# Kernel optimization log

Hardware: AMD Instinct MI355X
Metric: run time of the kernel (lower is better)

The kernel has to match this reference:

```python
"""Hybrid post-norm decoder block (DeepNorm + adaLN conditioning).

Each layer does:
  1) token mixing: parallel RWKV-7 time mixing and chunked GLA linear-attention branches on one
     adaLN-modulated input. A single combined input projection feeds both branches and the merge gates.
     Each branch is projected to D_MODEL, the branches are merged with per-channel sigmoid gates,
     then one output projection is applied.
  2) channel mixing: adaLN-modulated SwiGLU FFN.
Each sub-layer uses x <- LayerNorm(ALPHA * x + gate_c * sublayer(modulate(x, c))).

Inputs:  x (BATCH, SEQ, D_MODEL), c (BATCH, D_MODEL), per-layer weights stacked on a leading DEPTH axis.
Output:  (BATCH, SEQ, D_MODEL).
"""
import jax, jax.numpy as jnp
from jax import lax

D_MODEL = 1024
BATCH = 8
SEQ = 2048
DEPTH = 1

RW_HEAD = 64
RW_HEADS = 8
RW_WIDTH = RW_HEADS * RW_HEAD
DECAY_LORA = 64
AAA_LORA = 64
GATE_LORA = 128
RW_GN_EPS = 64e-5
RW_COLS = 3 * RW_WIDTH + DECAY_LORA + AAA_LORA + GATE_LORA
RW_SPLITS = [RW_WIDTH, 2 * RW_WIDTH, 3 * RW_WIDTH, 3 * RW_WIDTH + DECAY_LORA, 3 * RW_WIDTH + DECAY_LORA + AAA_LORA]

GLA_HEADS = 4
GLA_DK = 64
GLA_DV = 128
GLA_KW = GLA_HEADS * GLA_DK
GLA_VW = GLA_HEADS * GLA_DV
GLA_GATE_LORA = 16
GLA_TAU = 16.0
GLA_CHUNK = 64
GLA_NORM_EPS = 1e-5
GLA_COLS = 2 * GLA_KW + 2 * GLA_VW + GLA_GATE_LORA
GLA_SPLITS = [GLA_KW, 2 * GLA_KW, 2 * GLA_KW + GLA_VW, 2 * GLA_KW + 2 * GLA_VW]

N_IN = RW_COLS + GLA_COLS + 2 * D_MODEL

D_FF = ((-(-8 * D_MODEL // 3)) + 255) // 256 * 256

ALPHA = (2.0 * DEPTH) ** 0.25
BETA = (8.0 * DEPTH) ** -0.25
LN_EPS = 1e-5


def _layer_norm(x, eps):
    x32 = x.astype(jnp.float32)
    mu = jnp.mean(x32, -1, keepdims=True)
    var = jnp.mean(jnp.square(x32 - mu), -1, keepdims=True)
    return (x32 - mu) * lax.rsqrt(var + eps)


def _token_shift(p, mu):
    p_prev = jnp.pad(p, ((0, 0), (1, 0), (0, 0)))[:, :-1, :]
    return p + mu * (p_prev - p)


def _rwkv7_branch(p, mu, w0, w2, a0, a2, g2, k_k, k_a, r_k, gn_g, gn_b):
    B, T, _ = p.shape
    H, N = RW_HEADS, RW_HEAD
    f32 = jnp.float32
    p = _token_shift(p, mu)
    r, k, v, wd, ad, gd = jnp.split(p, RW_SPLITS, axis=-1)
    w = -jax.nn.softplus(-(w0 + jnp.tanh(wd) @ w2).astype(f32)) - 0.5
    decay = jnp.exp(-jnp.exp(w))
    a = jax.nn.sigmoid((a0 + ad @ a2).astype(f32))
    g = jax.nn.sigmoid(gd) @ g2
    kk = (k * k_k).astype(f32).reshape(B, T, H, N)
    kk = kk / jnp.maximum(jnp.sqrt(jnp.sum(kk * kk, -1, keepdims=True)), 1e-12)
    k = k.astype(f32) * (1.0 + (a - 1.0) * k_a.astype(f32))
    heads = lambda t: t.astype(f32).reshape(B, T, H, N)
    rh, kh, vh, wh, ah = heads(r), heads(k), heads(v), heads(decay), heads(a)
    bh = kk * ah

    def step(S, inp):
        r_t, w_t, k_t, v_t, kk_t, b_t = inp
        sa = jnp.einsum('bhvk,bhk->bhv', S, -kk_t)
        S = S * w_t[:, :, None, :] + sa[..., None] * b_t[:, :, None, :] + v_t[..., None] * k_t[:, :, None, :]
        return S, jnp.einsum('bhvk,bhk->bhv', S, r_t)

    xs = tuple(jnp.swapaxes(t, 0, 1) for t in (rh, wh, kh, vh, kk, bh))
    _, y = lax.scan(step, jnp.zeros((B, H, N, N), f32), xs)
    y = jnp.swapaxes(y, 0, 1)
    y = _layer_norm(y, RW_GN_EPS).reshape(B, T, RW_WIDTH) * gn_g.astype(f32) + gn_b.astype(f32)
    bonus = jnp.sum(rh * kh * r_k.astype(f32), -1, keepdims=True) * vh
    out = (y + bonus.reshape(B, T, RW_WIDTH)) * g.astype(f32)
    return out.astype(p.dtype)


def _gla_branch(p, a2, a_b, norm_g):
    B, T, _ = p.shape
    H, DK, DV, C = GLA_HEADS, GLA_DK, GLA_DV, GLA_CHUNK
    NC = T // C
    f32 = jnp.float32
    q, k, v, gg, ad = jnp.split(p, GLA_SPLITS, axis=-1)
    log_a = jax.nn.log_sigmoid((ad @ a2 + a_b).astype(f32)) / GLA_TAU

    def chunks(t, d):
        return t.astype(f32).reshape(B, NC, C, H, d).transpose(0, 3, 1, 2, 4)

    qc = chunks(q, DK) * (DK ** -0.5)
    kc, vc, lc = chunks(k, DK), chunks(v, DV), chunks(log_a, DK)
    b = jnp.cumsum(lc, axis=3)
    q_s = qc * jnp.exp(b)
    k_s = kc * jnp.exp(-b)
    causal = jnp.tril(jnp.ones((C, C), dtype=bool))
    att = jnp.where(causal, jnp.einsum('bhncd,bhnsd->bhncs', q_s, k_s), 0.0)
    o_intra = jnp.einsum('bhncs,bhnsv->bhncv', att, vc)
    b_last = b[:, :, :, -1:, :]
    chunk_kv = jnp.einsum('bhncd,bhncv->bhndv', kc * jnp.exp(b_last - b), vc)
    chunk_decay = jnp.exp(b_last[:, :, :, 0, :])

    def step(S, inp):
        dec, kv = inp
        return dec[..., None] * S + kv, S

    _, S_prev = lax.scan(step, jnp.zeros((B, H, DK, DV), f32),
                         (jnp.moveaxis(chunk_decay, 2, 0), jnp.moveaxis(chunk_kv, 2, 0)))
    S_prev = jnp.moveaxis(S_prev, 0, 2)
    o = o_intra + jnp.einsum('bhncd,bhndv->bhncv', q_s, S_prev)
    o = o.transpose(0, 2, 3, 1, 4).reshape(B, T, H, DV)
    o = o * lax.rsqrt(jnp.mean(o * o, -1, keepdims=True) + GLA_NORM_EPS) * norm_g.astype(f32)
    o = o.reshape(B, T, GLA_VW) * jax.nn.silu(gg.astype(f32))
    return o.astype(p.dtype)


def setup_inputs(seed: int = 0) -> dict:
    key = jax.random.key(seed)
    ks = jax.random.split(key, 32)
    L, D = DEPTH, D_MODEL
    nrm = lambda k, shape, s: jax.random.normal(k, shape, jnp.float32) * s
    rw_w0 = jnp.broadcast_to(jnp.linspace(-6.0, -1.0, RW_WIDTH, dtype=jnp.float32), (L, RW_WIDTH)) + nrm(ks[6], (L, RW_WIDTH), 0.1)
    return {
        "x": nrm(ks[0], (BATCH, SEQ, D), 1.0),
        "c": nrm(ks[1], (BATCH, D), 1.0),
        "w_ada": nrm(ks[2], (L, D, 6 * D), 0.5 * D ** -0.5),
        "b_ada": nrm(ks[3], (L, 6 * D), 0.02),
        "w_in": nrm(ks[4], (L, D, N_IN), D ** -0.5),
        "mu_rw": jax.random.uniform(ks[5], (L, RW_COLS), jnp.float32),
        "rw_w0": rw_w0,
        "rw_w2": nrm(ks[7], (L, DECAY_LORA, RW_WIDTH), 0.1 * DECAY_LORA ** -0.5),
        "rw_a0": nrm(ks[8], (L, RW_WIDTH), 0.1),
        "rw_a2": nrm(ks[9], (L, AAA_LORA, RW_WIDTH), 0.5 * AAA_LORA ** -0.5),
        "rw_g2": nrm(ks[10], (L, GATE_LORA, RW_WIDTH), GATE_LORA ** -0.5),
        "rw_k_k": 0.85 + nrm(ks[11], (L, RW_WIDTH), 0.02),
        "rw_k_a": 1.0 + nrm(ks[12], (L, RW_WIDTH), 0.02),
        "rw_r_k": nrm(ks[13], (L, RW_HEADS, RW_HEAD), 0.1),
        "rw_gn_g": 1.0 + nrm(ks[14], (L, RW_WIDTH), 0.05),
        "rw_gn_b": nrm(ks[15], (L, RW_WIDTH), 0.02),
        "gla_a2": nrm(ks[16], (L, GLA_GATE_LORA, GLA_KW), GLA_GATE_LORA ** -0.5),
        "gla_a_b": nrm(ks[17], (L, GLA_KW), 0.1),
        "gla_norm_g": 1.0 + nrm(ks[18], (L, GLA_DV), 0.05),
        "w_rw_branch": nrm(ks[19], (L, RW_WIDTH, D), BETA * RW_WIDTH ** -0.5),
        "w_gla_branch": nrm(ks[20], (L, GLA_VW, D), BETA * GLA_VW ** -0.5),
        "w_mix_out": nrm(ks[21], (L, D, D), BETA * D ** -0.5),
        "ln1_g": 1.0 + nrm(ks[22], (L, D), 0.05),
        "ln1_b": nrm(ks[23], (L, D), 0.02),
        "w_ffn_in": nrm(ks[24], (L, D, 2 * D_FF), D ** -0.5),
        "w_ffn_out": nrm(ks[25], (L, D_FF, D), BETA * D_FF ** -0.5),
        "ln2_g": 1.0 + nrm(ks[26], (L, D), 0.05),
        "ln2_b": nrm(ks[27], (L, D), 0.02),
    }


def reference(x, c, w_ada, b_ada, w_in, mu_rw, rw_w0, rw_w2, rw_a0, rw_a2, rw_g2, rw_k_k, rw_k_a,
              rw_r_k, rw_gn_g, rw_gn_b, gla_a2, gla_a_b, gla_norm_g, w_rw_branch, w_gla_branch,
              w_mix_out, ln1_g, ln1_b, w_ffn_in, w_ffn_out, ln2_g, ln2_b):
    for l in range(DEPTH):
        mod = (jax.nn.silu(c) @ w_ada[l] + b_ada[l])[:, None, :]
        shift1, scale1, gate1, shift2, scale2, gate2 = jnp.split(mod, 6, axis=-1)

        u = x * (1.0 + scale1) + shift1
        proj = u @ w_in[l]
        p_rw, p_gla, p_gate = jnp.split(proj, [RW_COLS, RW_COLS + GLA_COLS], axis=-1)
        gate_rw, gate_gla = jnp.split(p_gate, 2, axis=-1)
        o_rw = _rwkv7_branch(p_rw, mu_rw[l], rw_w0[l], rw_w2[l], rw_a0[l], rw_a2[l], rw_g2[l],
                             rw_k_k[l], rw_k_a[l], rw_r_k[l], rw_gn_g[l], rw_gn_b[l])
        o_gla = _gla_branch(p_gla, gla_a2[l], gla_a_b[l], gla_norm_g[l])
        merged = (jax.nn.sigmoid(gate_rw) * (o_rw @ w_rw_branch[l])
                  + jax.nn.sigmoid(gate_gla) * (o_gla @ w_gla_branch[l]))
        mix = merged @ w_mix_out[l]
        x = (_layer_norm(ALPHA * x + gate1 * mix, LN_EPS) * ln1_g[l] + ln1_b[l]).astype(x.dtype)

        u2 = x * (1.0 + scale2) + shift2
        h_gate, h_up = jnp.split(u2 @ w_ffn_in[l], 2, axis=-1)
        ffn = (jax.nn.silu(h_gate) * h_up) @ w_ffn_out[l]
        x = (_layer_norm(ALPHA * x + gate2 * ffn, LN_EPS) * ln2_g[l] + ln2_b[l]).astype(x.dtype)
    return x
```

## Files before the change

### kernel.hip

```cpp
#include <hip/hip_runtime.h>
#include <hip/hip_cooperative_groups.h>
#include <cstdio>
#include <cstdint>
namespace cg = cooperative_groups;
namespace pg8 {
#define PG8_LAS __attribute__((address_space(3)))
typedef unsigned short bf16_t;
typedef short bf16x8 __attribute__((ext_vector_type(8)));
typedef float f32x4 __attribute__((ext_vector_type(4)));
typedef unsigned u32x4 __attribute__((ext_vector_type(4)));
constexpr int BM = 256, BK = 64, HALF = 128, HTB = HALF * BK * 2  , STAGE_BYTES = 8 * HTB, NXCD = 8, WGM = 8;

__host__ __device__ __forceinline__ int lds_byte(int r, int c) { const int st = (r >> 4) * 2 + (c >> 5), rr = r & 15, cc = c & 31, ob = rr * 64 + cc * 2; return st * 1024 + (ob ^ (((ob >> 9) & 1) << 5)); }
__host__ __device__ __forceinline__ void stage_rc(int b, int& R, int& C) { const int st = b / 1024, sb = b % 1024, swz = sb ^ (((sb >> 9) & 1) << 5); R = (st >> 1) * 16 + swz / 64; C = (st & 1) * 32 + (swz % 64) / 2; }
__host__ __device__ __forceinline__ int perm32(int rho) { const int n = rho >> 4, i = rho & 15; return 8 * (i >> 2) + 4 * n + (i & 3); }

struct Unit { int pm, pn, part; };
struct Gemm { const bf16_t* A; const bf16_t* Bt; int M, N, K; const bf16_t* A2; int bpart; };

struct StaticOrder {
    int nM, nN, nwg, G, c;
    __host__ __device__ void init(int M, int N, int G_, int c_) { nM = M / BM; nN = N / BM; nwg = nM * nN; G = G_; c = c_; }
    __host__ __device__ bool next(int i, Unit& u) const {
        const long L = (long)i * G + c; if (L >= nwg) return false;
// ... 7 lines not shown

struct TwoPartOrder {
    StaticOrder S;
    __host__ __device__ void init(int M, int N, int G_, int c_) { S.init(M, N, G_, c_); }
    __host__ __device__ bool next(int i, Unit& u) const { if (!S.next(i >> 1, u)) return false; u.part = i & 1; return true; }
    __device__ __forceinline__ void a_ready(const Unit&) const {}
    __device__ __forceinline__ void done(const Unit&) const {}
};
__device__ __forceinline__ unsigned cvt_pk_bf16(float lo, float hi) { unsigned r; asm volatile("v_cvt_pk_bf16_f32 %0, %1, %2" : "=v"(r) : "v"(lo), "v"(hi)); return r; }
typedef float f32x2 __attribute__((ext_vector_type(2)));
template <class Epi, class Sched, bool ALIGN_EPI = false, bool SP2 = false>
__device__ __forceinline__ void gemm_phase(PG8_LAS unsigned char* lds, const Gemm g, const Sched& S, const Epi& E) {
    const int tid = threadIdx.x, wid = __builtin_amdgcn_readfirstlane(tid >> 6), lane = tid & 63, wr = wid >> 2, wc = wid & 3, fr = lane & 15, fq = lane >> 4;
    const int K = g.K, nt = K / BK;
    unsigned voffA[2], voffB[2];
#pragma unroll
    for (int i = 0; i < 2; ++i) { int R, C; stage_rc(tid * 16 + i * 8192, R, C); const int Rb = Epi::PERM ? ((R & ~31) + perm32(R & 31)) : R;
        voffA[i] = (unsigned)(R * K + C) * 2u; voffB[i] = (unsigned)(Rb * K + C) * 2u; }
    const size_t kstep = (size_t)(BK * 2);
    const size_t hstep = (size_t)HALF * K * 2;
    const size_t tstep = 2 * hstep;
    const unsigned ldsw = (unsigned)wid * 1024u;
    const int aoff = lds_byte(wr * 64 + fr, fq * 8), boff = lds_byte(wc * 32 + fr, fq * 8);
#define PG8_SA(b, h) (((b) * 2 + (h)) * HTB)
#define PG8_SB(b, h) ((4 + (b) * 2 + (h)) * HTB)
#define PG8_STAGE(bufoff, gbase, voff) do { _Pragma("unroll") for (int _i = 0; _i < 2; ++_i) \
        __builtin_amdgcn_global_load_lds((const unsigned*)((const char*)(gbase) + (voff)[_i]), (PG8_LAS unsigned*)(lds + (bufoff) + ldsw + _i * 8192), 16, 0, 0); } while (0)
#define PG8_LDA(dst, b, h) do { _Pragma("unroll") for (int m = 0; m < 4; ++m) _Pragma("unroll") for (int k = 0; k < 2; ++k) dst[m][k] = *(const PG8_LAS bf16x8*)(lds + PG8_SA(b, h) + aoff + m * 2048 + k * 1024); } while (0)
#define PG8_LDB(dst, b, h) do { _Pragma("unroll") for (int n = 0; n < 2; ++n) _Pragma("unroll") for (int k = 0; k < 2; ++k) dst[n][k] = *(const PG8_LAS bf16x8*)(lds + PG8_SB(b, h) + boff + n * 2048 + k * 1024); } while (0)
#define PG8_MMA(ai, bj, At, Bt) do { __builtin_amdgcn_s_setprio(1); _Pragma("unroll") for (int m = 0; m < 4; ++m) _Pragma("unroll") for (int n = 0; n < 2; ++n) _Pragma("unroll") for (int k = 0; k < 2; ++k) \
        acc[ai][bj][m][n] = __builtin_amdgcn_mfma_f32_16x16x32_bf16(Bt[n][k], At[m][k], acc[ai][bj][m][n], 0, 0, 0); __builtin_amdgcn_s_setprio(0); } while (0)
#define PG8_WAIT_V(n) asm volatile("s_waitcnt vmcnt(" #n ")" ::: "memory")
#define PG8_WAIT_L(n) asm volatile("s_waitcnt lgkmcnt(" #n ")" ::: "memory")
#define PG8_BAR __builtin_amdgcn_s_barrier()
#define PG8_SCHED __builtin_amdgcn_sched_barrier(0)
    Unit cur, nxt; int ui = 0;
    if (!S.next(0, cur)) return;
    f32x4 acc[2][2][4][2];
#pragma unroll
    for (int a = 0; a < 2; ++a)
#pragma unroll
        for (int b = 0; b < 2; ++b)
#pragma unroll
            for (int m = 0; m < 4; ++m)
#pragma unroll
                for (int n = 0; n < 2; ++n) acc[a][b][m][n] = (f32x4){0.f, 0.f, 0.f, 0.f};
    bf16x8 At[4][2], B0[2][2], B1[2][2];
    const char* cA = (const char*)(cur.part ? g.A2 : g.A) + (size_t)cur.pm * tstep; const char* cB = (const char*)g.Bt + (size_t)(cur.pn + cur.part * g.bpart) * tstep;
    S.a_ready(cur);
    if constexpr (SP2) {
        PG8_STAGE(PG8_SB(0, 0), cB, voffB); PG8_STAGE(PG8_SB(0, 1), cB + hstep, voffB); PG8_STAGE(PG8_SA(0, 0), cA, voffA); PG8_STAGE(PG8_SA(0, 1), cA + hstep, voffA);
        if (wr == 1) PG8_BAR;
        PG8_WAIT_V(2); PG8_BAR;
        PG8_STAGE(PG8_SB(1, 0), cB + kstep, voffB); PG8_STAGE(PG8_SA(1, 0), cA + kstep, voffA); PG8_STAGE(PG8_SB(1, 1), cB + hstep + kstep, voffB);
        PG8_WAIT_V(6); PG8_BAR;
    } else {
        PG8_STAGE(PG8_SB(0, 0), cB, voffB); PG8_STAGE(PG8_SA(0, 0), cA, voffA); PG8_STAGE(PG8_SB(0, 1), cB + hstep, voffB); PG8_STAGE(PG8_SA(0, 1), cA + hstep, voffA);
        if (wr == 1) PG8_BAR;
        PG8_WAIT_V(4); PG8_BAR;
        PG8_STAGE(PG8_SB(1, 0), cB + kstep, voffB); PG8_STAGE(PG8_SA(1, 0), cA + kstep, voffA); PG8_STAGE(PG8_SB(1, 1), cB + hstep + kstep, voffB);
        PG8_WAIT_V(6); PG8_BAR;
    }
    for (;;) {
        const bool has_next = S.next(ui + 1, nxt);
        const char* nA = has_next ? (const char*)(nxt.part ? g.A2 : g.A) + (size_t)nxt.pm * tstep : cA; const char* nB = has_next ? (const char*)g.Bt + (size_t)(nxt.pn + nxt.part * g.bpart) * tstep : cB;
        for (int t = 0; t < nt; t += 2) {
            const bool last = (t == nt - 2);
            const char* a1 = cA + (size_t)(t + 1) * kstep;
            const char* a2 = last ? nA : cA + (size_t)(t + 2) * kstep; const char* b2 = last ? nB : cB + (size_t)(t + 2) * kstep;
            const char* a3 = a2 + kstep; const char* b3 = b2 + kstep;
            if (last && has_next) S.a_ready(nxt);
            if constexpr (SP2) {
            PG8_LDB(B0, 0, 0); PG8_LDB(B1, 0, 1); PG8_SCHED; PG8_LDA(At, 0, 0); PG8_STAGE(PG8_SA(1, 1), a1 + hstep, voffA);
            PG8_WAIT_V(8); PG8_WAIT_L(0); PG8_BAR; PG8_MMA(0, 0, At, B0); PG8_MMA(0, 1, At, B1); PG8_BAR; PG8_SCHED;
            PG8_LDA(At, 0, 1); PG8_STAGE(PG8_SB(0, 0), b2, voffB); PG8_STAGE(PG8_SB(0, 1), b2 + hstep, voffB); PG8_STAGE(PG8_SA(0, 0), a2, voffA);
            PG8_WAIT_V(8); PG8_WAIT_L(0); PG8_BAR; PG8_MMA(1, 0, At, B0); PG8_MMA(1, 1, At, B1); PG8_BAR; PG8_SCHED;
            PG8_LDB(B0, 1, 0); PG8_LDB(B1, 1, 1); PG8_SCHED; PG8_LDA(At, 1, 0); PG8_STAGE(PG8_SA(0, 1), a2 + hstep, voffA);
            PG8_WAIT_V(8); PG8_WAIT_L(0); PG8_BAR; PG8_MMA(0, 0, At, B0); PG8_MMA(0, 1, At, B1); PG8_BAR; PG8_SCHED;
            PG8_LDA(At, 1, 1); PG8_STAGE(PG8_SB(1, 0), b3, voffB); PG8_STAGE(PG8_SB(1, 1), b3 + hstep, voffB); PG8_STAGE(PG8_SA(1, 0), a3, voffA);
            PG8_WAIT_V(8); PG8_WAIT_L(0); PG8_BAR; PG8_MMA(1, 0, At, B0); PG8_MMA(1, 1, At, B1); PG8_BAR; PG8_SCHED;
            } else {
            PG8_LDB(B0, 0, 0); PG8_SCHED; PG8_LDA(At, 0, 0); PG8_STAGE(PG8_SA(1, 1), a1 + hstep, voffA);
            PG8_WAIT_L(8); PG8_BAR; PG8_WAIT_L(0); PG8_MMA(0, 0, At, B0); PG8_BAR; PG8_SCHED;
            PG8_LDB(B1, 0, 1); PG8_STAGE(PG8_SB(0, 0), b2, voffB);
            PG8_BAR; PG8_WAIT_L(0); PG8_MMA(0, 1, At, B1); PG8_BAR;
            PG8_LDA(At, 0, 1); PG8_STAGE(PG8_SA(0, 0), a2, voffA);
            PG8_BAR; PG8_WAIT_L(0); PG8_MMA(1, 0, At, B0); PG8_BAR; PG8_SCHED;
            PG8_STAGE(PG8_SB(0, 1), b2 + hstep, voffB);
            PG8_WAIT_V(6); PG8_BAR; PG8_MMA(1, 1, At, B1); PG8_BAR;
            PG8_LDB(B0, 1, 0); PG8_SCHED; PG8_LDA(At, 1, 0); PG8_STAGE(PG8_SA(0, 1), a2 + hstep, voffA);
            PG8_WAIT_L(8); PG8_BAR; PG8_WAIT_L(0); PG8_MMA(0, 0, At, B0); PG8_BAR; PG8_SCHED;
            PG8_LDB(B1, 1, 1); PG8_STAGE(PG8_SB(1, 0), b3, voffB);
            PG8_BAR; PG8_WAIT_L(0); PG8_MMA(0, 1, At, B1); PG8_BAR;
            PG8_LDA(At, 1, 1); PG8_STAGE(PG8_SA(1, 0), a3, voffA);
            PG8_BAR; PG8_WAIT_L(0); PG8_MMA(1, 0, At, B0); PG8_BAR; PG8_SCHED;
            PG8_STAGE(PG8_SB(1, 1), b3 + hstep, voffB);
            PG8_WAIT_V(6); PG8_BAR; PG8_MMA(1, 1, At, B1); PG8_BAR;
            }
        }
        if constexpr (ALIGN_EPI) { if (wr == 0) PG8_BAR; }
        bool midp = false; if constexpr (Epi::TWO_PART) midp = (cur.part == 0);
        if constexpr (Epi::TWO_PART) { if (midp) E.mid(acc, cur, wr, wc, fr, fq); else E(acc, cur, wr, wc, fr, fq); } else { E(acc, cur, wr, wc, fr, fq); }
        if (!has_next) break;
        if (!midp) {
#pragma unroll
        for (int a = 0; a < 2; ++a)
#pragma unroll
            for (int b = 0; b < 2; ++b)
#pragma unroll
                for (int m = 0; m < 4; ++m)
#pragma unroll
                    for (int n = 0; n < 2; ++n) acc[a][b][m][n] = (f32x4){0.f, 0.f, 0.f, 0.f};
        }
        cur = nxt; cA = nA; cB = nB; ++ui;
        if constexpr (ALIGN_EPI) { if (wr == 1) PG8_BAR; }
    }
    PG8_WAIT_V(0);
    if constexpr (!ALIGN_EPI) { if (wr == 0) PG8_BAR; }
    PG8_BAR;
    if constexpr (Epi::AFTER_DRAIN) { E.fused(acc, cur, wr, wc, fr, fq, lds, wid, lane); S.done(cur); }
#undef PG8_SA
#undef PG8_SB
#undef PG8_STAGE
#undef PG8_LDA
#undef PG8_LDB
#undef PG8_MMA
#undef PG8_WAIT_V
#undef PG8_WAIT_L
#undef PG8_BAR
#undef PG8_SCHED
}
}
#ifndef REP_RW
#define REP_RW 1
#endif
#ifndef REP_GLA
#define REP_GLA 1
#endif

#define LAS __attribute__((address_space(3)))
typedef unsigned short bf16;
typedef float f4 __attribute__((ext_vector_type(4)));
typedef float f2 __attribute__((ext_vector_type(2)));
typedef unsigned u4 __attribute__((ext_vector_type(4)));
typedef unsigned u2 __attribute__((ext_vector_type(2)));

constexpr int NT = 512, NWAVE = 8;
constexpr int D = 1024, NBATCH = 8, SEQ = 2048, M = NBATCH * SEQ;
constexpr int RWC = 1792, GLCP = 1792, NGATE = 2048, NPROJ = 5632, NIN = 5392, DFF = 2816;
constexpr float ALPHA = 1.189207115002721f, LN_EPS = 1e-5f, GN_EPS = 64e-5f, GLA_EPS = 1e-5f;
constexpr int LDS_BYTES = 147456;

constexpr size_t MiB = 1u << 20;
constexpr size_t WS_MOD = 0, WS_SB = 1 * MiB, WS_WIN = 2 * MiB, WS_W1 = 13 * MiB, WS_W2 = 24 * MiB, WS_WBR = 30 * MiB, WS_WMIX = 32 * MiB,
                 WS_U = 36 * MiB, WS_RWP = 68 * MiB, WS_GLAP = 124 * MiB, WS_GATES = 180 * MiB, WS_MG = 68 * MiB, WS_H = 68 * MiB,
                 WS_DECG = 1 * MiB + 512 * 1024, WS_W2T = 1 * MiB + 768 * 1024, WS_A2T = WS_W2T + 65536, WS_G2T = WS_A2T + 65536, WS_KDT = 244 * MiB, WS_INVN = 252 * MiB;

__device__ __forceinline__ unsigned f2bf(float f) { unsigned u = __builtin_bit_cast(unsigned, f); return (u + 0x7fffu + ((u >> 16) & 1u)) >> 16; }
__device__ __forceinline__ unsigned pk2(float lo, float hi) { return f2bf(lo) | (f2bf(hi) << 16); }
__device__ __forceinline__ float bf2f(unsigned short b) { return __builtin_bit_cast(float, ((unsigned)b) << 16); }
__device__ __forceinline__ float bflo(unsigned w) { return __builtin_bit_cast(float, w << 16); }
__device__ __forceinline__ float bfhi(unsigned w) { return __builtin_bit_cast(float, w & 0xffff0000u); }
__device__ __forceinline__ float sigm(float x) { return 1.f / (1.f + __expf(-x)); }
__device__ __forceinline__ float wave_sum(float v) {
#pragma unroll
    for (int o = 1; o < 64; o <<= 1) v += __shfl_xor(v, o);
    return v;
}
template <int CTRL> __device__ __forceinline__ float dppf(float x) { return __builtin_bit_cast(float, __builtin_amdgcn_mov_dpp(__builtin_bit_cast(int, x), CTRL, 0xf, 0xf, true)); }
__device__ __forceinline__ float reduce16(float x) { x += dppf<0xB1>(x); x += dppf<0x4E>(x); x += dppf<0x141>(x); x += dppf<0x128>(x); return x; }
#define LDS_WAIT() asm volatile("s_waitcnt lgkmcnt(0)" ::: "memory")

struct Args { const float* in[28]; float* out; unsigned char* ws; };

struct EpiProj {
    static constexpr bool PERM = true, AFTER_DRAIN = false, TWO_PART = false;
    bf16 *RWP, *GLAP, *GATES;
    __device__ __forceinline__ void operator()(const pg8::f32x4 (&acc)[2][2][4][2], const pg8::Unit& u, int wr, int wc, int fr, int fq) const {
        bf16* base; int ldc, colt; bool sg;
        if (u.pn < 7) { base = RWP; ldc = RWC; colt = u.pn * 256; sg = false; }
        else if (u.pn < 14) { base = GLAP; ldc = GLCP; colt = (u.pn - 7) * 256; sg = false; }
        else { base = GATES; ldc = NGATE; colt = (u.pn - 14) * 256; sg = true; }
        const int row0 = u.pm * 256 + wr * 64 + fr, col0 = colt + wc * 32 + 8 * fq;
#pragma unroll
        for (int ai = 0; ai < 2; ++ai)
#pragma unroll
            for (int m = 0; m < 4; ++m) { bf16* rowp = base + (size_t)(row0 + ai * 128 + m * 16) * ldc + col0;
#pragma unroll
                for (int bj = 0; bj < 2; ++bj) { pg8::f32x4 v0 = acc[ai][bj][m][0], v1 = acc[ai][bj][m][1];
                    if (sg) {
#pragma unroll
                        for (int j = 0; j < 4; ++j) { v0[j] = sigm(v0[j]); v1[j] = sigm(v1[j]); } }
                    u4 w; w.x = pk2(v0[0], v0[1]); w.y = pk2(v0[2], v0[3]); w.z = pk2(v1[0], v1[1]); w.w = pk2(v1[2], v1[3]);
                    *(u4*)(rowp + bj * 128) = w; } }
    }
};
struct EpiGate {
    static constexpr bool PERM = true, AFTER_DRAIN = false, TWO_PART = true;
    bf16* MG; const bf16* GATES;
    __device__ __forceinline__ void mid(pg8::f32x4 (&acc)[2][2][4][2], const pg8::Unit& u, int wr, int wc, int fr, int fq) const {
        const int row0 = u.pm * 256 + wr * 64 + fr, col0 = u.pn * 256 + wc * 32 + 8 * fq;
#pragma unroll
        for (int ai = 0; ai < 2; ++ai)
#pragma unroll
            for (int m = 0; m < 4; ++m) { const size_t off = (size_t)(row0 + ai * 128 + m * 16) * NGATE + col0;
#pragma unroll
                for (int bj = 0; bj < 2; ++bj) { const u4 ga = *(const u4*)(GATES + off + bj * 128), gb = *(const u4*)(GATES + off + 1024 + bj * 128);
                    acc[ai][bj][m][0][0] *= bflo(ga.x) / bflo(gb.x); acc[ai][bj][m][0][1] *= bfhi(ga.x) / bfhi(gb.x); acc[ai][bj][m][0][2] *= bflo(ga.y) / bflo(gb.y); acc[ai][bj][m][0][3] *= bfhi(ga.y) / bfhi(gb.y);
                    acc[ai][bj][m][1][0] *= bflo(ga.z) / bflo(gb.z); acc[ai][bj][m][1][1] *= bfhi(ga.z) / bfhi(gb.z); acc[ai][bj][m][1][2] *= bflo(ga.w) / bflo(gb.w); acc[ai][bj][m][1][3] *= bfhi(ga.w) / bfhi(gb.w); } }
    }
    __device__ __forceinline__ void operator()(const pg8::f32x4 (&acc)[2][2][4][2], const pg8::Unit& u, int wr, int wc, int fr, int fq) const {
        const int row0 = u.pm * 256 + wr * 64 + fr, col0 = u.pn * 256 + wc * 32 + 8 * fq;
#pragma unroll
        for (int ai = 0; ai < 2; ++ai)
#pragma unroll
            for (int m = 0; m < 4; ++m) { const int row = row0 + ai * 128 + m * 16;
#pragma unroll
                for (int bj = 0; bj < 2; ++bj) { const pg8::f32x4 v0 = acc[ai][bj][m][0], v1 = acc[ai][bj][m][1];
                    const u4 gt = *(const u4*)(GATES + (size_t)row * NGATE + 1024 + col0 + bj * 128);
                    u4 w; w.x = pk2(v0[0] * bflo(gt.x), v0[1] * bfhi(gt.x)); w.y = pk2(v0[2] * bflo(gt.y), v0[3] * bfhi(gt.y));
                    w.z = pk2(v1[0] * bflo(gt.z), v1[1] * bfhi(gt.z)); w.w = pk2(v1[2] * bflo(gt.w), v1[3] * bfhi(gt.w));
                    *(u4*)(MG + (size_t)row * D + col0 + bj * 128) = w; } }
    }
};
struct EpiRes {
    static constexpr bool PERM = false, AFTER_DRAIN = false, TWO_PART = false;
    const float* base; float* out; const float* gate;
    __device__ __forceinline__ void operator()(const pg8::f32x4 (&acc)[2][2][4][2], const pg8::Unit& u, int wr, int wc, int fr, int fq) const {
        const int row0 = u.pm * 256 + wr * 64 + fr, col0 = u.pn * 256 + wc * 32 + 4 * fq;
        const float* gp = gate + (size_t)(u.pm >> 3) * 6144 + col0;
        pg8::f32x4 gv[2][2];
#pragma unroll
        for (int bj = 0; bj < 2; ++bj)
#pragma unroll
            for (int n = 0; n < 2; ++n) gv[bj][n] = *(const pg8::f32x4*)(gp + bj * 128 + n * 16);
#pragma unroll
        for (int ai = 0; ai < 2; ++ai)
#pragma unroll
            for (int m = 0; m < 4; ++m) { const size_t off = (size_t)(row0 + ai * 128 + m * 16) * D + col0;
#pragma unroll
                for (int bj = 0; bj < 2; ++bj)
#pragma unroll
                    for (int n = 0; n < 2; ++n) { const pg8::f32x4 bs = *(const pg8::f32x4*)(base + off + bj * 128 + n * 16);
                        *(pg8::f32x4*)(out + off + bj * 128 + n * 16) = bs * ALPHA + gv[bj][n] * acc[ai][bj][m][n]; } }
    }
};
struct EpiSwiGLU {
    static constexpr bool PERM = true, AFTER_DRAIN = false, TWO_PART = false;
    bf16* H;
    __device__ __forceinline__ void operator()(const pg8::f32x4 (&acc)[2][2][4][2], const pg8::Unit& u, int wr, int wc, int fr, int fq) const {
        const int row0 = u.pm * 256 + wr * 64 + fr, col0 = u.pn * 128 + wc * 32 + 8 * fq;
#pragma unroll
        for (int ai = 0; ai < 2; ++ai)
#pragma unroll
            for (int m = 0; m < 4; ++m) { bf16* rowp = H + (size_t)(row0 + ai * 128 + m * 16) * DFF + col0;
                float h[8];
#pragma unroll
                for (int n = 0; n < 2; ++n)
#pragma unroll
                    for (int j = 0; j < 4; ++j) { const float g = acc[ai][0][m][n][j], up = acc[ai][1][m][n][j]; h[n * 4 + j] = g * sigm(g) * up; }
                u4 w; w.x = pk2(h[0], h[1]); w.y = pk2(h[2], h[3]); w.z = pk2(h[4], h[5]); w.w = pk2(h[6], h[7]);
                *(u4*)rowp = w; }
    }
};

__device__ __forceinline__ void p0_mod(const float* c, const float* w_ada, const float* b_ada, float* MOD, LAS float* ldsf) {
    const int tid = threadIdx.x;
    for (int cb = blockIdx.x; cb < 192; cb += gridDim.x) {
        LAS float* sc = ldsf; LAS float* red = ldsf + 8192;
        for (int i = tid; i < 8192; i += NT) { const float v = c[i]; sc[i] = v * sigm(v); }
        __syncthreads();
        const int cc = tid & 31, kp = tid >> 5, j = cb * 32 + cc;
        float acc[8];
#pragma unroll
        for (int b = 0; b < 8; ++b) acc[b] = 0.f;
#pragma unroll
        for (int hh = 0; hh < 2; ++hh) { float wv[32];
#pragma unroll
            for (int i = 0; i < 32; ++i) wv[i] = w_ada[(size_t)(kp + 16 * (hh * 32 + i)) * 6144 + j];
#pragma unroll
            for (int i = 0; i < 32; ++i) { const int k = kp + 16 * (hh * 32 + i);
#pragma unroll
                for (int b = 0; b < 8; ++b) acc[b] += sc[b * 1024 + k] * wv[i]; } }
#pragma unroll
        for (int b = 0; b < 8; ++b) red[(kp * 8 + b) * 32 + cc] = acc[b];
        __syncthreads();
        if (tid < 256) { const int b = tid >> 5; float s = 0.f;
#pragma unroll
            for (int q = 0; q < 16; ++q) s += red[(q * 8 + b) * 32 + cc];
            MOD[b * 6144 + j] = s + b_ada[j]; }
        __syncthreads();
    }
}
__device__ __forceinline__ int rowmap(int mode, int n) {
    if (mode == 1) return n < 3344 ? n : n + 240;
    if (mode == 2) { const int j = n < 2816 ? n : n - 2816; return (j >> 7) * 256 + (n < 2816 ? 0 : 128) + (j & 127); }
    return n;
}
__device__ __forceinline__ void tr_item(const float* W, int K, int N, bf16* WT, int ldt, int koff, int row_off, int mode, LAS float* scr, int item, int lane) {
    const int nblk = (N + 31) / 32, kb = item / nblk, nb = item % nblk, k0 = 64 * kb, n0 = 32 * nb;
    const int ncol = n0 + (lane & 31); const bool okc = ncol < N;
    float tv[32];
#pragma unroll
    for (int i = 0; i < 32; ++i) { const int kk = 2 * i + (lane >> 5); tv[i] = okc ? W[(size_t)(k0 + kk) * N + ncol] : 0.f; }
#pragma unroll
    for (int i = 0; i < 32; ++i) { const int kk = 2 * i + (lane >> 5); scr[kk * 33 + (lane & 31)] = tv[i]; }
    LDS_WAIT();
    const int c = lane & 7;
#pragma unroll
    for (int j = 0; j < 4; ++j) { const int n = (lane >> 3) + 8 * j; const LAS float* s = scr + (8 * c) * 33 + n;
        u4 o; o.x = pk2(s[0 * 33], s[1 * 33]); o.y = pk2(s[2 * 33], s[3 * 33]); o.z = pk2(s[4 * 33], s[5 * 33]); o.w = pk2(s[6 * 33], s[7 * 33]);
        if (n0 + n < N) *(u4*)(WT + (size_t)(rowmap(mode, n0 + n) + row_off) * ldt + koff + k0 + 8 * c) = o; }
    LDS_WAIT();
}
__device__ __forceinline__ void p0_weights(const Args& a, LAS float* ldsf) {
    const int tid = threadIdx.x, lane = tid & 63, wave = tid >> 6;
    LAS float* scr = ldsf + wave * 4096;
    const int gw = blockIdx.x * NWAVE + wave, NGW = gridDim.x * NWAVE;
    bf16* WinT = (bf16*)(a.ws + WS_WIN); bf16* W1T = (bf16*)(a.ws + WS_W1); bf16* W2T = (bf16*)(a.ws + WS_W2); bf16* WbrT = (bf16*)(a.ws + WS_WBR); bf16* WmixT = (bf16*)(a.ws + WS_WMIX);
    constexpr int I_IN = 16 * 169, I_F1 = 16 * 176, I_F2 = 44 * 32, I_BR = 8 * 32, I_MX = 16 * 32, I_L1 = 16, I_L2 = 32;
    constexpr int NITEMS = I_IN + I_F1 + I_F2 + 2 * I_BR + I_MX + 2 * I_L1 + I_L2;
    for (int it = gw; it < NITEMS; it += NGW) {
        int r = it;
        if (r < I_IN) { tr_item(a.in[4], 1024, NIN, WinT, 1024, 0, 0, 1, scr, r, lane); continue; } r -= I_IN;
// ... 196 lines not shown
#endif
#ifndef REP_PROD
#define REP_PROD 1
#endif
#define RW_CONS2(cc) do { if (REP_CONS > 1) { const f2 sA0 = sA, sB0 = sB; RW_CONSUME(cc); sA = sA0; sB = sB0; } RW_CONSUME(cc); } while (0)
#define RW_PROD2(cc, SF) do { if (REP_PROD > 1 && (cc) + 1 < NCH) { RW_FINAL(((cc) + 1) & 63, ((cc) + 1) & 1, SF); } } while (0)
    __syncthreads();
    if (wave >= 4) { RW_LOAD(0, A); RW_LOAD(1, B); RW_FINAL(0, 0, A); }
    __syncthreads();
#ifndef DUP_CONS
#define DUP_CONS 0
#endif
    f2 sA = {0.f, 0.f}, sB = {0.f, 0.f}; f2 dA = {0.f, 0.f}, dB = {0.f, 0.f};
    for (int cc_ = 0; cc_ < NCH; cc_ += 2) {
        if (wave < 4) { if (REP_RW > 1 && (cc_ & 63) == 0) { sA = (f2){0.f, 0.f}; sB = (f2){0.f, 0.f}; } RW_CONS2(cc_); } else { RW_PRODUCE(cc_, A, B); RW_PROD2(cc_, B); if (DUP_CONS) RW_CONSUME_(cc_, 1024, dA, dB); }
        __syncthreads();
        if (wave < 4) { RW_CONS2(cc_ + 1); } else { RW_PRODUCE(cc_ + 1, B, A); RW_PROD2(cc_ + 1, A); if (DUP_CONS) RW_CONSUME_(cc_ + 1, 1024, dA, dB); }
        __syncthreads();
    }
    if (wave >= 4) RW_YOUT((NCH - 1) & 63);
#undef RW_LOAD
#undef RW_FINAL
#undef RW_YOUT
#undef RW_CONSUME
#undef RW_CONSUME_
#undef RW_OPS
#undef RW_UPDATE
#undef RW_PRODUCE
}
__device__ __forceinline__ void gla_unit(const Args& a, LAS unsigned char* L, int unit) {
    typedef short bf16x8 __attribute__((ext_vector_type(8)));
    const int tid = threadIdx.x, lane = tid & 63, wave = tid >> 6, fr = lane & 15, fq = lane >> 4;
    const int bh = unit >> 3, vs = unit & 7, b = bh >> 2, h = bh & 3;
    const bf16* GLAP = (const bf16*)(a.ws + WS_GLAP); bf16* Oraw = (bf16*)(a.ws + WS_U + 16 * MiB);
    const bf16* KDT = (const bf16*)(a.ws + WS_KDT); const float* DECG = (const float*)(a.ws + WS_DECG);
    constexpr int P = 72;
    LAS bf16* Qs = (LAS bf16*)L; LAS bf16* Ks = Qs + 64 * P; LAS bf16* Kdt = Ks + 64 * P; LAS bf16* Att = Kdt + 64 * P;
    LAS bf16* Vt = Att + 64 * P; LAS bf16* St = Vt + 16 * P;
    LAS float* DEC = (LAS float*)(St + 2 * 16 * P);
    const size_t mb = (size_t)b * SEQ;
    constexpr int NCH = 32 * REP_GLA;
    const int lt = tid >> 3, lp = tid & 7;
    u4 pq, pk, pd, pv; float pdec;
#define GLA_LOAD(c) do { const size_t m0 = mb + (size_t)(c) * 64; const bf16* p = GLAP + (m0 + lt) * GLCP + h * 64 + lp * 8; pq = *(const u4*)p; pk = *(const u4*)(p + 256); \
        const int uc = bh * 32 + (c); pd = *(const u4*)(KDT + ((size_t)uc * 64 + lt) * 64 + lp * 8); \
        if (tid < 128) pv = *(const u4*)(GLAP + (m0 + (tid >> 1)) * GLCP + 512 + h * 128 + vs * 16 + (tid & 1) * 8); \
        if (tid < 64) pdec = DECG[uc * 64 + tid]; } while (0)
#define GLA_STORE() do { *(LAS u4*)(Qs + lt * P + lp * 8) = pq; *(LAS u4*)(Ks + lt * P + lp * 8) = pk; *(LAS u4*)(Kdt + lt * P + lp * 8) = pd; \
        if (tid < 128) { const int t = tid >> 1, v0 = (tid & 1) * 8; Vt[(v0 + 0) * P + t] = (bf16)(pv.x & 0xffffu); Vt[(v0 + 1) * P + t] = (bf16)(pv.x >> 16); Vt[(v0 + 2) * P + t] = (bf16)(pv.y & 0xffffu); Vt[(v0 + 3) * P + t] = (bf16)(pv.y >> 16); \
            Vt[(v0 + 4) * P + t] = (bf16)(pv.z & 0xffffu); Vt[(v0 + 5) * P + t] = (bf16)(pv.z >> 16); Vt[(v0 + 6) * P + t] = (bf16)(pv.w & 0xffffu); Vt[(v0 + 7) * P + t] = (bf16)(pv.w >> 16); } \
        if (tid < 64) DEC[tid] = pdec; } while (0)
    __syncthreads();
    for (int i = tid; i < 2 * 16 * P; i += NT) St[i] = 0;
    GLA_LOAD(0); GLA_STORE();
    pg8::f32x4 Sacc = {0.f, 0.f, 0.f, 0.f};
    __syncthreads();
    for (int cc_ = 0; cc_ < NCH; ++cc_) {
        const int c = cc_ & 31;
        if (REP_GLA > 1 && c == 0 && cc_ > 0) { Sacc = (pg8::f32x4){0.f, 0.f, 0.f, 0.f}; for (int i = tid; i < 2 * 16 * P; i += NT) St[i] = 0; __syncthreads(); }
        if (cc_ + 1 < NCH) GLA_LOAD((cc_ + 1) & 31);
        { const int mt = wave >> 1;
          const bf16x8 qa0 = *(const LAS bf16x8*)(Qs + (16 * mt + fr) * P + fq * 8), qa1 = *(const LAS bf16x8*)(Qs + (16 * mt + fr) * P + 32 + fq * 8);
#pragma unroll
          for (int u = 0; u < 2; ++u) { const int nt = 2 * (wave & 1) + u; pg8::f32x4 acc = {0.f, 0.f, 0.f, 0.f};
            if (nt <= mt) { const bf16x8 kb0 = *(const LAS bf16x8*)(Ks + (16 * nt + fr) * P + fq * 8), kb1 = *(const LAS bf16x8*)(Ks + (16 * nt + fr) * P + 32 + fq * 8);
                acc = __builtin_amdgcn_mfma_f32_16x16x32_bf16(qa0, kb0, acc, 0, 0, 0); acc = __builtin_amdgcn_mfma_f32_16x16x32_bf16(qa1, kb1, acc, 0, 0, 0); }
#pragma unroll
            for (int j = 0; j < 4; ++j) { const bool keep = (nt < mt) || (nt == mt && fr <= fq * 4 + j); Att[(16 * mt + fq * 4 + j) * P + 16 * nt + fr] = (bf16)f2bf(keep ? acc[j] : 0.f); } } }
        __syncthreads();
        { const LAS bf16* Sc = St + (cc_ & 1) * 16 * P; LAS bf16* Sn = St + ((cc_ + 1) & 1) * 16 * P;
          const bf16x8 vb0 = *(const LAS bf16x8*)(Vt + fr * P + fq * 8), vb1 = *(const LAS bf16x8*)(Vt + fr * P + 32 + fq * 8);
          if (wave < 4) { const int mt = wave; pg8::f32x4 acc = {0.f, 0.f, 0.f, 0.f};
            const bf16x8 aa0 = *(const LAS bf16x8*)(Att + (16 * mt + fr) * P + fq * 8), aa1 = *(const LAS bf16x8*)(Att + (16 * mt + fr) * P + 32 + fq * 8);
            const bf16x8 qa0 = *(const LAS bf16x8*)(Qs + (16 * mt + fr) * P + fq * 8), qa1 = *(const LAS bf16x8*)(Qs + (16 * mt + fr) * P + 32 + fq * 8);
            const bf16x8 sb0 = *(const LAS bf16x8*)(Sc + fr * P + fq * 8), sb1 = *(const LAS bf16x8*)(Sc + fr * P + 32 + fq * 8);
            acc = __builtin_amdgcn_mfma_f32_16x16x32_bf16(aa0, vb0, acc, 0, 0, 0); acc = __builtin_amdgcn_mfma_f32_16x16x32_bf16(aa1, vb1, acc, 0, 0, 0);
            acc = __builtin_amdgcn_mfma_f32_16x16x32_bf16(qa0, sb0, acc, 0, 0, 0); acc = __builtin_amdgcn_mfma_f32_16x16x32_bf16(qa1, sb1, acc, 0, 0, 0);
#pragma unroll
            for (int j = 0; j < 4; ++j) Oraw[(mb + (size_t)c * 64 + 16 * mt + fq * 4 + j) * 512 + h * 128 + vs * 16 + fr] = (bf16)f2bf(acc[j]);
          } else { const int dt = wave - 4;
            const bf16x8 ka0 = *(const LAS bf16x8*)(Kdt + (16 * dt + fr) * P + fq * 8), ka1 = *(const LAS bf16x8*)(Kdt + (16 * dt + fr) * P + 32 + fq * 8);
            const f4 dc = *(const LAS f4*)(DEC + 16 * dt + fq * 4);
            Sacc[0] *= dc.x; Sacc[1] *= dc.y; Sacc[2] *= dc.z; Sacc[3] *= dc.w;
            Sacc = __builtin_amdgcn_mfma_f32_16x16x32_bf16(ka0, vb0, Sacc, 0, 0, 0); Sacc = __builtin_amdgcn_mfma_f32_16x16x32_bf16(ka1, vb1, Sacc, 0, 0, 0);
            *(LAS u2*)(Sn + fr * P + 16 * dt + fq * 4) = (u2){pk2(Sacc[0], Sacc[1]), pk2(Sacc[2], Sacc[3])}; } }
        __syncthreads();
        if (cc_ + 1 < NCH) GLA_STORE();
        __syncthreads();
    }
#undef GLA_LOAD
#undef GLA_STORE
}
__device__ __forceinline__ void p5_post(const Args& a) {
    const int tid = threadIdx.x, lane = tid & 63, wave = tid >> 6;
    const int gw = blockIdx.x * NWAVE + wave, NGW = gridDim.x * NWAVE;
    const bf16* __restrict__ RWP = (const bf16*)(a.ws + WS_RWP); const bf16* __restrict__ GLAP = (const bf16*)(a.ws + WS_GLAP);
    bf16* Yraw = (bf16*)(a.ws + WS_U); bf16* Oraw = (bf16*)(a.ws + WS_U + 16 * MiB);
    const bf16* __restrict__ G = (const bf16*)(a.out + (size_t)12 * MiB); const float* __restrict__ SB = (const float*)(a.ws + WS_SB);
    const float* mu = a.in[5]; const float* gng = a.in[14]; const float* gnb = a.in[15]; const float* nrm = a.in[18];
    const float ng0 = nrm[lane], ng1 = nrm[64 + lane];
    for (int m = gw; m < M; m += NGW) {
        const int t = m & 2047; const size_t mq = t ? (size_t)(m - 1) : (size_t)m;
        float y[8], vp[8], vq[8], g[8], sb[8], o0[4], o1[4], g0[4], g1[4];
#pragma unroll
        for (int h = 0; h < 8; ++h) { const int col = h * 64 + lane; y[h] = bf2f(Yraw[(size_t)m * 512 + col]); vp[h] = bf2f(RWP[(size_t)m * RWC + 1024 + col]); vq[h] = bf2f(RWP[mq * RWC + 1024 + col]);
            g[h] = bf2f(G[(size_t)m * 512 + col]); sb[h] = SB[(size_t)m * 8 + h]; }
#pragma unroll
        for (int h = 0; h < 4; ++h) { const int c0 = h * 128 + lane, c1 = c0 + 64; o0[h] = bf2f(Oraw[(size_t)m * 512 + c0]); o1[h] = bf2f(Oraw[(size_t)m * 512 + c1]);
            g0[h] = bf2f(GLAP[(size_t)m * GLCP + 1024 + c0]); g1[h] = bf2f(GLAP[(size_t)m * GLCP + 1024 + c1]); }
#pragma unroll
        for (int h = 0; h < 8; ++h) { const int col = h * 64 + lane;
            const float v = vp[h] + mu[1024 + col] * ((t ? vq[h] : 0.f) - vp[h]);
            float sm = reduce16(y[h]); sm += __shfl_xor(sm, 16); sm += __shfl_xor(sm, 32);
            const float mean = sm * (1.f / 64.f); const float dl = y[h] - mean; float sv = reduce16(dl * dl); sv += __shfl_xor(sv, 16); sv += __shfl_xor(sv, 32);
            const float yn = dl * rsqrtf(sv * (1.f / 64.f) + GN_EPS) * gng[col] + gnb[col];
            Yraw[(size_t)m * 512 + col] = (bf16)f2bf((yn + sb[h] * v) * g[h]); }
#pragma unroll
        for (int h = 0; h < 4; ++h) { const int c0 = h * 128 + lane, c1 = c0 + 64;
            float ms = reduce16(o0[h] * o0[h] + o1[h] * o1[h]); ms += __shfl_xor(ms, 16); ms += __shfl_xor(ms, 32);
            const float rs = rsqrtf(ms * (1.f / 128.f) + GLA_EPS);
            Oraw[(size_t)m * 512 + c0] = (bf16)f2bf(o0[h] * rs * ng0 * g0[h] * sigm(g0[h])); Oraw[(size_t)m * 512 + c1] = (bf16)f2bf(o1[h] * rs * ng1 * g1[h] * sigm(g1[h])); }
    }
}
__device__ __forceinline__ void ln_rows(float* X, const float* __restrict__ g, const float* __restrict__ bta, const float* __restrict__ MOD, bf16* __restrict__ U2) {
    const int tid = threadIdx.x, lane = tid & 63, wave = tid >> 6;
    const int gw = blockIdx.x * NWAVE + wave, NGW = gridDim.x * NWAVE;
    f4 gg[4], bb[4];
#pragma unroll
    for (int j = 0; j < 4; ++j) { gg[j] = ((const f4*)g)[lane + 64 * j]; bb[j] = ((const f4*)bta)[lane + 64 * j]; }
    for (int m = gw; m < M; m += NGW) {
        f4* xr = (f4*)(X + (size_t)m * D) + lane; f4 v[4], sh[4], sc[4]; float s = 0.f;
        const int b = m >> 11;
#pragma unroll
        for (int j = 0; j < 4; ++j) { v[j] = xr[64 * j]; s += (v[j].x + v[j].y) + (v[j].z + v[j].w); }
        if (U2) {
#pragma unroll
            for (int j = 0; j < 4; ++j) { sh[j] = ((const f4*)(MOD + b * 6144 + 3072))[lane + 64 * j]; sc[j] = ((const f4*)(MOD + b * 6144 + 4096))[lane + 64 * j]; } }
        float sm = reduce16(s); sm += __shfl_xor(sm, 16); sm += __shfl_xor(sm, 32);
        const float mean = sm * (1.f / D); float s2 = 0.f;
#pragma unroll
        for (int j = 0; j < 4; ++j) { v[j] = v[j] - mean; s2 += (v[j].x * v[j].x + v[j].y * v[j].y) + (v[j].z * v[j].z + v[j].w * v[j].w); }
        float sq = reduce16(s2); sq += __shfl_xor(sq, 16); sq += __shfl_xor(sq, 32);
        const float rstd = rsqrtf(sq * (1.f / D) + LN_EPS);
#pragma unroll
        for (int j = 0; j < 4; ++j) { const f4 r = v[j] * rstd * gg[j] + bb[j]; xr[64 * j] = r;
            if (U2) { const f4 uu = r * (sc[j] + 1.0f) + sh[j]; u2 w; w.x = pk2(uu.x, uu.y); w.y = pk2(uu.z, uu.w); ((u2*)(U2 + (size_t)m * D))[lane + 64 * j] = w; } }
    }
}

#ifndef REPMASK
#define REPMASK 0
#endif
#define PH_BEGIN(k) _Pragma("unroll") for (int rep_ = 0; rep_ < 1 + ((REPMASK >> (k)) & 1); ++rep_) {
#define PH_END() grid.sync(); }
__global__ void __launch_bounds__(NT, 2) fwd_mega(Args a) {
    extern __shared__ __attribute__((aligned(16))) unsigned char lds[];
    cg::grid_group grid = cg::this_grid();
    LAS unsigned char* L = (LAS unsigned char*)lds; LAS float* ldsf = (LAS float*)lds;
    unsigned char* ws = a.ws;
    float* MOD = (float*)(ws + WS_MOD);
    bf16* U = (bf16*)(ws + WS_U);
    const int G = gridDim.x;
    PH_BEGIN(0)
    p0_mod(a.in[1], a.in[2], a.in[3], MOD, ldsf);
    p0_weights(a, ldsf);
    PH_END()
    PH_BEGIN(1)
    p1_modulate(a.in[0], MOD, U);
    PH_END()
    PH_BEGIN(2)
    { pg8::Gemm g{U, (const bf16*)(ws + WS_WIN), M, NPROJ, D, U, 0}; pg8::StaticOrder S; S.init(M, NPROJ, G, (int)blockIdx.x);
      EpiProj E{(bf16*)(ws + WS_RWP), (bf16*)(ws + WS_GLAP), (bf16*)(ws + WS_GATES)};
      pg8::gemm_phase<EpiProj, pg8::StaticOrder, true, true>(L, g, S, E); }
    PH_END()
    PH_BEGIN(3)
    p3_lora(a, L);
    gla_pre(a, ldsf);
    PH_END()
    PH_BEGIN(4)
    for (int unit = blockIdx.x; unit < 256; unit += G) rw_scan_unit(a, ldsf, unit);
    __syncthreads();
    for (int unit = blockIdx.x; unit < 256; unit += G) gla_unit(a, L, unit);
    PH_END()
    PH_BEGIN(5)
    p5_post(a);
    PH_END()
    PH_BEGIN(6)
    { pg8::Gemm g{U, (const bf16*)(ws + WS_WBR), M, D, 512, (const bf16*)(ws + WS_U + 16 * MiB), 4}; pg8::TwoPartOrder S; S.init(M, D, G, (int)blockIdx.x);
      EpiGate E{(bf16*)(ws + WS_MG), (const bf16*)(ws + WS_GATES)};
      pg8::gemm_phase<EpiGate, pg8::TwoPartOrder, true, true>(L, g, S, E); }
    PH_END()
    PH_BEGIN(7)
    { pg8::Gemm g{(const bf16*)(ws + WS_MG), (const bf16*)(ws + WS_WMIX), M, D, D, (const bf16*)(ws + WS_MG), 0}; pg8::StaticOrder S; S.init(M, D, G, (int)blockIdx.x);
      EpiRes E{a.in[0], a.out, MOD + 2048};
      pg8::gemm_phase<EpiRes, pg8::StaticOrder, true, true>(L, g, S, E); }
    PH_END()
    PH_BEGIN(8)
    ln_rows(a.out, a.in[22], a.in[23], MOD, U);
    PH_END()
    PH_BEGIN(9)
    { pg8::Gemm g{U, (const bf16*)(ws + WS_W1), M, 2 * DFF, D, U, 0}; pg8::StaticOrder S; S.init(M, 2 * DFF, G, (int)blockIdx.x);
      EpiSwiGLU E{(bf16*)(ws + WS_H)};
      pg8::gemm_phase<EpiSwiGLU, pg8::StaticOrder, true, true>(L, g, S, E); }
    PH_END()
    PH_BEGIN(10)
    { pg8::Gemm g{(const bf16*)(ws + WS_H), (const bf16*)(ws + WS_W2), M, D, DFF, (const bf16*)(ws + WS_H), 0}; pg8::StaticOrder S; S.init(M, D, G, (int)blockIdx.x);
      EpiRes E{a.out, a.out, MOD + 5120};
      pg8::gemm_phase<EpiRes, pg8::StaticOrder, true, true>(L, g, S, E); }
    PH_END()
    PH_BEGIN(11)
    ln_rows(a.out, a.in[26], a.in[27], MOD, nullptr);
    }
}

extern "C" void kernel_launch(void* const* d_in, const int* in_sizes, int n_in, void* d_out, int out_size, void* d_ws, size_t ws_size, hipStream_t stream) {
    static int grid = 0;
    if (grid == 0) {
        int dev = 0, cus = 0, per_cu = 0;
        hipGetDevice(&dev);
        hipDeviceGetAttribute(&cus, hipDeviceAttributeMultiprocessorCount, dev);
        if (hipFuncSetAttribute((const void*)fwd_mega, hipFuncAttributeMaxDynamicSharedMemorySize, LDS_BYTES) != hipSuccess) fprintf(stderr, "hipFuncSetAttribute failed\n");
        if (hipOccupancyMaxActiveBlocksPerMultiprocessor(&per_cu, (const void*)fwd_mega, NT, LDS_BYTES) != hipSuccess || per_cu < 1) { fprintf(stderr, "occupancy query: %d\n", per_cu); per_cu = 1; }
        (void)hipGetLastError();
        grid = cus * 1;
        if (grid <= 0) grid = 256;
    }
    Args a{};
    for (int i = 0; i < 28; ++i) a.in[i] = (const float*)d_in[i];
    a.out = (float*)d_out; a.ws = (unsigned char*)d_ws;
    void* args[] = {&a};
    hipError_t e = hipLaunchCooperativeKernel((const void*)fwd_mega, dim3(grid), dim3(NT), args, LDS_BYTES, stream);
    if (e != hipSuccess) fprintf(stderr, "cooperative launch failed: %s (grid %d)\n", hipGetErrorString(e), grid);
}
```

Baseline: 1.346 ms.

## Replace cooperative grid.sync with hierarchical per-XCD atomic barrier

Swaps the cooperative-groups grid.sync between phases for a custom two-level barrier. Blocks first arrive on a per-XCD counter, then one leader per XCD arrives on a global counter, so less cross-die atomic traffic lands on a single address. The counters are zeroed with a memset before each launch, and a spin timeout escape is added. The first phase still uses grid.sync so every block can register its XCD before the custom barrier is used. The cost is an extra memset launch and the risk of subtle memory-ordering or hang bugs, since release and acquire fences are placed by hand.

```diff
diff --git a/kernel.hip b/kernel.hip
--- a/kernel.hip
+++ b/kernel.hip
@@ -183,7 +183,7 @@
 constexpr int LDS_BYTES = 147456;
 
 constexpr size_t MiB = 1u << 20;
-constexpr size_t WS_MOD = 0, WS_SB = 1 * MiB, WS_WIN = 2 * MiB, WS_W1 = 13 * MiB, WS_W2 = 24 * MiB, WS_WBR = 30 * MiB, WS_WMIX = 32 * MiB,
+constexpr size_t WS_MOD = 0, WS_BAR = 256 * 1024, WS_SB = 1 * MiB, WS_WIN = 2 * MiB, WS_W1 = 13 * MiB, WS_W2 = 24 * MiB, WS_WBR = 30 * MiB, WS_WMIX = 32 * MiB,
                  WS_U = 36 * MiB, WS_RWP = 68 * MiB, WS_GLAP = 124 * MiB, WS_GATES = 180 * MiB, WS_MG = 68 * MiB, WS_H = 68 * MiB,
                  WS_DECG = 1 * MiB + 512 * 1024, WS_W2T = 1 * MiB + 768 * 1024, WS_A2T = WS_W2T + 65536, WS_G2T = WS_A2T + 65536, WS_KDT = 244 * MiB, WS_INVN = 252 * MiB;
 
@@ -201,6 +201,76 @@
 template <int CTRL> __device__ __forceinline__ float dppf(float x) { return __builtin_bit_cast(float, __builtin_amdgcn_mov_dpp(__builtin_bit_cast(int, x), CTRL, 0xf, 0xf, true)); }
 __device__ __forceinline__ float reduce16(float x) { x += dppf<0xB1>(x); x += dppf<0x4E>(x); x += dppf<0x141>(x); x += dppf<0x128>(x); return x; }
 #define LDS_WAIT() asm volatile("s_waitcnt lgkmcnt(0)" ::: "memory")
+
+
+#define XB_TMO      128
+#define XB_XCNT(j)  (256  + 64 * (j))
+#define XB_XSUB(j)  (1280 + 64 * (j))
+#define XB_XGEN(j)  (2304 + 64 * (j))
+#define XB_TOP      3328
+#define XB_TOPGEN   3392
+#define XCD_BAR_WORDS 3456
+#define XB_SPIN_CAP (1u << 18)
+
+__device__ __forceinline__ unsigned xb_ld(unsigned* p)              { return __hip_atomic_load(p, __ATOMIC_RELAXED, __HIP_MEMORY_SCOPE_AGENT); }
+__device__ __forceinline__ unsigned xb_add(unsigned* p, unsigned v) { return __hip_atomic_fetch_add(p, v, __ATOMIC_RELAXED, __HIP_MEMORY_SCOPE_AGENT); }
+__device__ __forceinline__ unsigned xb_xcc_id() { return (unsigned)__builtin_amdgcn_s_getreg((3 << 11) | 20) & 0xFu; }
+#define XB_SPIN(cond, bar) do { unsigned _sp = 0; while (cond) { __builtin_amdgcn_s_sleep(1); \
+    if ((++_sp & 255u) == 0u) { if (xb_ld(&(bar)[XB_TMO])) break; if (_sp > XB_SPIN_CAP) { atomicAdd(&(bar)[XB_TMO], 1u); break; } } } } while (0)
+
+struct XcdBarrier {
+    unsigned* bar; unsigned x;
+    volatile LAS unsigned* st;
+};
+
+__device__ __forceinline__ XcdBarrier xcd_barrier_post(unsigned* bar, volatile LAS unsigned* st) {
+    XcdBarrier b; b.bar = bar; b.x = xb_xcc_id(); b.st = st;
+    if (threadIdx.x == 0) (void)xb_add(&bar[XB_XCNT(b.x)], 1u);
+    return b;
+}
+__device__ __forceinline__ void xcd_barrier_complete(unsigned* bar, unsigned x, unsigned& nloc, unsigned& nx) {
+    const unsigned G = gridDim.x * gridDim.y * gridDim.z;
+    unsigned sum, cnt, mine, sp = 0u;
+    for (;;) {
+        sum = 0u; cnt = 0u; mine = 0u;
+#pragma unroll
+        for (unsigned j = 0; j < 16; ++j) { const unsigned c = xb_ld(&bar[XB_XCNT(j)]); sum += c; cnt += (c > 0u) ? 1u : 0u; mine = (j == x) ? c : mine; }
+        if (sum == G) break;
+        __builtin_amdgcn_s_sleep(1);
+        if ((++sp & 255u) == 0u) { if (xb_ld(&bar[XB_TMO])) break; if (sp > XB_SPIN_CAP) { atomicAdd(&bar[XB_TMO], 1u); break; } }
+    }
+    nloc = mine > 0u ? mine : 1u; nx = cnt > 0u ? cnt : 1u;
+}
+
+__device__ __forceinline__ void xcd_barrier(const XcdBarrier& b) {
+    asm volatile("s_waitcnt vmcnt(0)" ::: "memory");
+    __syncthreads();
+    if (threadIdx.x == 0) {
+        unsigned* bar = b.bar;
+        __builtin_amdgcn_s_waitcnt(0);
+        unsigned nloc = b.st[0], nx = b.st[1];
+        if (nloc == 0u) { xcd_barrier_complete(bar, b.x, nloc, nx); b.st[0] = nloc; b.st[1] = nx; }
+        const unsigned old = xb_add(&bar[XB_XSUB(b.x)], 1u);
+        const unsigned gen = old / nloc;
+        if (old + 1u == (gen + 1u) * nloc) {
+            __builtin_amdgcn_fence(__ATOMIC_RELEASE, "agent");
+            asm volatile("s_waitcnt vmcnt(0)" ::: "memory");
+            const unsigned og = xb_add(&bar[XB_TOP], 1u);
+            const unsigned tg = og / nx;
+            if (og + 1u == (tg + 1u) * nx) xb_add(&bar[XB_TOPGEN], 1u);
+            else XB_SPIN(xb_ld(&bar[XB_TOPGEN]) == tg, bar);
+            __builtin_amdgcn_fence(__ATOMIC_ACQUIRE, "agent");
+            xb_add(&bar[XB_XGEN(b.x)], 1u);
+            asm volatile("s_waitcnt vmcnt(0)" ::: "memory");
+        } else {
+            XB_SPIN(xb_ld(&bar[XB_XGEN(b.x)]) == gen, bar);
+            __builtin_amdgcn_fence(__ATOMIC_ACQUIRE, "agent");
+            asm volatile("s_waitcnt vmcnt(0)" ::: "memory");
+        }
+    }
+    __syncthreads();
+}
+
 
 struct Args { const float* in[28]; float* out; unsigned char* ws; };
 
@@ -703,7 +773,8 @@
 #define REPMASK 0
 #endif
 #define PH_BEGIN(k) _Pragma("unroll") for (int rep_ = 0; rep_ < 1 + ((REPMASK >> (k)) & 1); ++rep_) {
-#define PH_END() grid.sync(); }
+#define PH_END() xcd_barrier(xbar); }
+#define PH_END_CG() grid.sync(); }
 __global__ void __launch_bounds__(NT, 2) fwd_mega(Args a) {
     extern __shared__ __attribute__((aligned(16))) unsigned char lds[];
     cg::grid_group grid = cg::this_grid();
@@ -712,10 +783,14 @@
     float* MOD = (float*)(ws + WS_MOD);
     bf16* U = (bf16*)(ws + WS_U);
     const int G = gridDim.x;
+    volatile LAS unsigned* xst = (volatile LAS unsigned*)(L + LDS_BYTES - 16);
+    if (threadIdx.x < 4) xst[threadIdx.x] = 0u;
+    __syncthreads();
+    XcdBarrier xbar = xcd_barrier_post((unsigned*)(ws + WS_BAR), xst);
     PH_BEGIN(0)
     p0_mod(a.in[1], a.in[2], a.in[3], MOD, ldsf);
     p0_weights(a, ldsf);
-    PH_END()
+    PH_END_CG()
     PH_BEGIN(1)
     p1_modulate(a.in[0], MOD, U);
     PH_END()
@@ -759,6 +834,13 @@
       EpiRes E{a.out, a.out, MOD + 5120};
       pg8::gemm_phase<EpiRes, pg8::StaticOrder, true, true>(L, g, S, E); }
     PH_END()
+#ifdef PROBE_SYNC
+    for (int q_ = 0; q_ < 10; ++q_) xcd_barrier(xbar);
+#endif
+#ifdef PROBE_LN
+    ln_rows((float*)(ws + WS_GATES), a.in[22], a.in[23], MOD, (bf16*)(ws + WS_H));
+    xcd_barrier(xbar);
+#endif
     PH_BEGIN(11)
     ln_rows(a.out, a.in[26], a.in[27], MOD, nullptr);
     }
@@ -779,6 +861,7 @@
     Args a{};
     for (int i = 0; i < 28; ++i) a.in[i] = (const float*)d_in[i];
     a.out = (float*)d_out; a.ws = (unsigned char*)d_ws;
+    (void)hipMemsetAsync((unsigned char*)d_ws + WS_BAR, 0, 16384, stream);
     void* args[] = {&a};
     hipError_t e = hipLaunchCooperativeKernel((const void*)fwd_mega, dim3(grid), dim3(NT), args, LDS_BYTES, stream);
     if (e != hipSuccess) fprintf(stderr, "cooperative launch failed: %s (grid %d)\n", hipGetErrorString(e), grid);
```

Result: faster. 1.194 ms (-11.3%).
